# Kernel optimization log

Measured on AMD Instinct MI355X. Metric: run time of the kernel, lower is better.

The kernel has to match this reference:

```python
import math
import jax
import jax.numpy as jnp
from jax import lax

D_MODEL = 1024
BATCH = 8
SEQ = 8192
DEPTH = 1
DEC_BATCH = 32
DEC_SEQ = 64
PAST_LEN = 4096

CHUNK = 64
Q_BLOCK = 128
D_MIX = D_MODEL
D_ATTN = D_MIX // 2
D_SSM = D_MIX - D_ATTN
N_HEADS = 8
QK_NOPE = 64
QK_ROPE = 32
V_DIM = D_ATTN // N_HEADS
KV_LORA = 256
Q_LORA = 768
ROPE_THETA = 10000.0
SSM_GROUP = 16
N_SSM_GROUPS = D_SSM // SSM_GROUP
SSM_STATE = 64
D_FF = 4 * D_MODEL
D_IN = Q_LORA + KV_LORA + QK_ROPE + D_SSM
SPLITS = (Q_LORA, Q_LORA + KV_LORA, Q_LORA + KV_LORA + QK_ROPE)
SOFTMAX_SCALE = (QK_NOPE + QK_ROPE) ** -0.5
EPS = 1e-6
NEG_INF = -1e30


def rmsnorm(x, g):
    xf = x.astype(jnp.float32)
    y = xf * lax.rsqrt(jnp.mean(xf * xf, axis=-1, keepdims=True) + EPS)
    return (y * g.astype(jnp.float32)).astype(x.dtype)


def apply_rope(x, pos):
    rdim = x.shape[-1]
    half = rdim // 2
    inv_freq = ROPE_THETA ** (-(jnp.arange(half, dtype=jnp.float32) * 2.0) / rdim)
    ang = pos.astype(jnp.float32)[:, None] * inv_freq[None, :]
    cos = jnp.cos(ang)[None, :, None, :]
    sin = jnp.sin(ang)[None, :, None, :]
    xf = x.astype(jnp.float32)
    x1, x2 = xf[..., :half], xf[..., half:]
    return jnp.concatenate([x1 * cos - x2 * sin, x1 * sin + x2 * cos], axis=-1).astype(x.dtype)


def chunk_attention(q, k, v, q_pos, k_pos):
    s = jnp.einsum("bqhd,bkhd->bhqk", q, k, preferred_element_type=jnp.float32) * SOFTMAX_SCALE
    visible = (k_pos[None, :] // CHUNK) <= (q_pos[:, None] // CHUNK)
    s = jnp.where(visible[None, None], s, NEG_INF)
    p = jax.nn.softmax(s, axis=-1)
    return jnp.einsum("bhqk,bkhd->bqhd", p.astype(v.dtype), v)


def mla_attention(q, k, v, q_pos, k_pos):
    bsz, t = q.shape[0], q.shape[1]
    if t <= Q_BLOCK:
        return chunk_attention(q, k, v, q_pos, k_pos)
    nb = t // Q_BLOCK
    qb = q.reshape(bsz, nb, Q_BLOCK, N_HEADS, q.shape[-1]).transpose(1, 0, 2, 3, 4)
    pb = q_pos.reshape(nb, Q_BLOCK)
    ob = lax.map(lambda args: chunk_attention(args[0], k, v, args[1], k_pos), (qb, pb))
    return ob.transpose(1, 0, 2, 3, 4).reshape(bsz, t, N_HEADS, V_DIM)


def s5_discretize(a_re, a_im, log_step):
    dt = jnp.exp(log_step.astype(jnp.float32))[:, None]
    lr, li = a_re.astype(jnp.float32), a_im.astype(jnp.float32)
    mag = jnp.exp(lr * dt)
    lb_re, lb_im = mag * jnp.cos(li * dt), mag * jnp.sin(li * dt)
    nr, ni = lb_re - 1.0, lb_im
    den = lr * lr + li * li
    coef_re = (nr * lr + ni * li) / den
    coef_im = (ni * lr - nr * li) / den
    return lb_re, lb_im, coef_re, coef_im


def _ssm_combine(e1, e2):
    a1r, a1i, b1r, b1i = e1
    a2r, a2i, b2r, b2i = e2
    return (a1r * a2r - a1i * a2i,
            a1r * a2i + a1i * a2r,
            a2r * b1r - a2i * b1i + b2r,
            a2r * b1i + a2i * b1r + b2i)


def s5_mixer(u, h0_re, h0_im, a_re, a_im, log_step, b_re, b_im, c_re, c_im, d_skip, w_glu):
    bsz, t, _ = u.shape
    f32 = jnp.float32
    lb_re, lb_im, coef_re, coef_im = s5_discretize(a_re, a_im, log_step)
    uf = u.astype(f32).reshape(bsz, t, N_SSM_GROUPS, SSM_GROUP)
    bu_re = jnp.einsum("btgp,gnp->btgn", uf, b_re.astype(f32))
    bu_im = jnp.einsum("btgp,gnp->btgn", uf, b_im.astype(f32))
    x_re = coef_re * bu_re - coef_im * bu_im
    x_im = coef_re * bu_im + coef_im * bu_re
    h0r, h0i = h0_re.astype(f32), h0_im.astype(f32)
    x_re = x_re.at[:, 0].add(lb_re * h0r - lb_im * h0i)
    x_im = x_im.at[:, 0].add(lb_re * h0i + lb_im * h0r)
    shape = (1, t, N_SSM_GROUPS, SSM_STATE)
    a_r = jnp.broadcast_to(lb_re, shape)
    a_i = jnp.broadcast_to(lb_im, shape)
    _, _, h_re, h_im = lax.associative_scan(_ssm_combine, (a_r, a_i, x_re, x_im), axis=1)
    y = (jnp.einsum("btgn,gpn->btgp", h_re, c_re.astype(f32))
         - jnp.einsum("btgn,gpn->btgp", h_im, c_im.astype(f32))
         + d_skip.astype(f32).reshape(N_SSM_GROUPS, SSM_GROUP) * uf)
    y = jax.nn.gelu(y.reshape(bsz, t, D_SSM))
    y = y * jax.nn.sigmoid(y @ w_glu.astype(f32))
    return y.astype(u.dtype), h_re[:, -1].astype(h0_re.dtype), h_im[:, -1].astype(h0_im.dtype)


def hybrid_layer(x, pos, past_latent, past_k_rope, past_pos, h0_re, h0_im,
                 g_mix, w_in, g_q_a, w_q_up, g_kv_a, w_kv_up, a_re, a_im, log_step,
                 b_re, b_im, c_re, c_im, d_skip, w_glu, g_attn_out, g_ssm_out, w_out,
                 g_mlp, w_up, w_down):
    bsz, t, _ = x.shape
    xn = rmsnorm(x, g_mix)
    c_q, c_kv, k_pe, u = jnp.split(xn @ w_in, SPLITS, axis=-1)
    q = (rmsnorm(c_q, g_q_a) @ w_q_up).reshape(bsz, t, N_HEADS, QK_NOPE + QK_ROPE)
    q = jnp.concatenate([q[..., :QK_NOPE], apply_rope(q[..., QK_NOPE:], pos)], axis=-1)
    latent = rmsnorm(c_kv, g_kv_a)
    k_rope = apply_rope(k_pe[:, :, None, :], pos)[:, :, 0, :]
    if past_latent is None:
        all_latent, all_k_rope, k_pos = latent, k_rope, pos
    else:
        all_latent = jnp.concatenate([past_latent, latent], axis=1)
        all_k_rope = jnp.concatenate([past_k_rope, k_rope], axis=1)
        k_pos = jnp.concatenate([past_pos, pos], axis=0)
    tk = all_latent.shape[1]
    kv = (all_latent @ w_kv_up).reshape(bsz, tk, N_HEADS, QK_NOPE + V_DIM)
    k = jnp.concatenate(
        [kv[..., :QK_NOPE], jnp.broadcast_to(all_k_rope[:, :, None, :], (bsz, tk, N_HEADS, QK_ROPE))],
        axis=-1)
    v = kv[..., QK_NOPE:]
    attn = mla_attention(q, k, v, pos, k_pos).reshape(bsz, t, D_ATTN)
    ssm, h_re, h_im = s5_mixer(u, h0_re, h0_im, a_re, a_im, log_step,
                               b_re, b_im, c_re, c_im, d_skip, w_glu)
    mixed = jnp.concatenate([rmsnorm(attn, g_attn_out), rmsnorm(ssm, g_ssm_out)], axis=-1) @ w_out
    h = x + mixed
    hn = rmsnorm(h, g_mlp)
    h = h + jnp.square(jax.nn.relu(hn @ w_up)) @ w_down
    return h, latent, k_rope, h_re, h_im


def setup_inputs(seed: int = 0) -> dict:
    key = jax.random.key(seed)
    ks = jax.random.split(key, 32)
    f32 = jnp.float32
    nrm = lambda k, shape, scale: jax.random.normal(k, shape, f32) * scale
    gain = lambda k, shape: 1.0 + 0.01 * jax.random.normal(k, shape, f32)
    L, G, N, P = DEPTH, N_SSM_GROUPS, SSM_STATE, SSM_GROUP
    n_idx = jnp.arange(N, dtype=f32)
    a_re = -0.5 + 0.01 * jax.random.normal(ks[6], (L, G, N), f32)
    a_im = math.pi * n_idx[None, None, :] + 0.01 * jax.random.normal(ks[7], (L, G, N), f32)
    log_step = jax.random.uniform(ks[8], (L, G), f32, math.log(1e-3), math.log(1e-1))
    return {
        "x_prompt": nrm(ks[0], (BATCH, SEQ, D_MODEL), 1.0),
        "x_sample": nrm(ks[1], (DEC_BATCH, DEC_SEQ, D_MODEL), 1.0),
        "cache_kv_latent": nrm(ks[2], (L, DEC_BATCH, PAST_LEN, KV_LORA), 1.0),
        "cache_k_rope": nrm(ks[3], (L, DEC_BATCH, PAST_LEN, QK_ROPE), 1.0),
        "state_ssm_re": nrm(ks[4], (L, DEC_BATCH, G, N), 0.5),
        "state_ssm_im": nrm(ks[5], (L, DEC_BATCH, G, N), 0.5),
        "g_mix": gain(ks[9], (L, D_MODEL)),
        "w_in": nrm(ks[10], (L, D_MODEL, D_IN), D_MODEL ** -0.5),
        "g_q_a": gain(ks[11], (L, Q_LORA)),
        "w_q_up": nrm(ks[12], (L, Q_LORA, N_HEADS * (QK_NOPE + QK_ROPE)), Q_LORA ** -0.5),
        "g_kv_a": gain(ks[13], (L, KV_LORA)),
        "w_kv_up": nrm(ks[14], (L, KV_LORA, N_HEADS * (QK_NOPE + V_DIM)), KV_LORA ** -0.5),
        "a_re": a_re,
        "a_im": a_im,
        "log_step": log_step,
        "b_re": nrm(ks[15], (L, G, N, P), (2 * P) ** -0.5),
        "b_im": nrm(ks[16], (L, G, N, P), (2 * P) ** -0.5),
        "c_re": nrm(ks[17], (L, G, P, N), N ** -0.5),
        "c_im": nrm(ks[18], (L, G, P, N), N ** -0.5),
        "d_skip": nrm(ks[19], (L, D_SSM), 1.0),
        "w_glu": nrm(ks[20], (L, D_SSM, D_SSM), D_SSM ** -0.5),
        "g_attn_out": gain(ks[21], (L, D_ATTN)),
        "g_ssm_out": gain(ks[22], (L, D_SSM)),
        "w_out": nrm(ks[23], (L, D_MIX, D_MODEL), D_MIX ** -0.5),
        "g_mlp": gain(ks[24], (L, D_MODEL)),
        "w_up": nrm(ks[25], (L, D_MODEL, D_FF), D_MODEL ** -0.5),
        "w_down": nrm(ks[26], (L, D_FF, D_MODEL), D_FF ** -0.5),
        "g_final": gain(ks[27], (D_MODEL,)),
    }


def reference(x_prompt, x_sample, cache_kv_latent, cache_k_rope, state_ssm_re, state_ssm_im,
              g_mix, w_in, g_q_a, w_q_up, g_kv_a, w_kv_up, a_re, a_im, log_step,
              b_re, b_im, c_re, c_im, d_skip, w_glu, g_attn_out, g_ssm_out, w_out,
              g_mlp, w_up, w_down, g_final):
    layer_weights = (g_mix, w_in, g_q_a, w_q_up, g_kv_a, w_kv_up, a_re, a_im, log_step,
                     b_re, b_im, c_re, c_im, d_skip, w_glu, g_attn_out, g_ssm_out, w_out,
                     g_mlp, w_up, w_down)

    def trunk(x, pos, past_latent, past_k_rope, past_pos, h0_re, h0_im):
        lat_out, kr_out, hr_out, hi_out = [], [], [], []
        for layer in range(DEPTH):
            w_l = [w[layer] for w in layer_weights]
            x, lat, kr, hr, hi = hybrid_layer(
                x, pos,
                None if past_latent is None else past_latent[layer],
                None if past_k_rope is None else past_k_rope[layer],
                past_pos, h0_re[layer], h0_im[layer], *w_l)
            lat_out.append(lat)
            kr_out.append(kr)
            hr_out.append(hr)
            hi_out.append(hi)
        return (rmsnorm(x, g_final), jnp.stack(lat_out), jnp.stack(kr_out),
                jnp.stack(hr_out), jnp.stack(hi_out))

    bp, tp = x_prompt.shape[0], x_prompt.shape[1]
    pos_p = jnp.arange(tp, dtype=jnp.int32)
    h0p = jnp.zeros((DEPTH, bp, N_SSM_GROUPS, SSM_STATE), state_ssm_re.dtype)
    y_prompt, lat_p, kr_p, hr_p, hi_p = trunk(x_prompt, pos_p, None, None, None, h0p, h0p)

    past = cache_kv_latent.shape[2]
    ts = x_sample.shape[1]
    past_pos = jnp.arange(past, dtype=jnp.int32)
    pos_s = past + jnp.arange(ts, dtype=jnp.int32)
    y_sample, lat_s, kr_s, hr_s, hi_s = trunk(x_sample, pos_s, cache_kv_latent, cache_k_rope,
                                              past_pos, state_ssm_re, state_ssm_im)
    return (y_prompt, y_sample, lat_p, kr_p, hr_p, hi_p, lat_s, kr_s, hr_s, hi_s)
```

## Files before the change

kernel.hip:

```cpp
#include <hip/hip_runtime.h>
#include <hip/hip_cooperative_groups.h>
#include <stdint.h>
#include <cstdio>
namespace cg = cooperative_groups;
#define DI __device__ __forceinline__

typedef unsigned short bf16_t;
typedef short bf16x8 __attribute__((ext_vector_type(8)));
typedef float f32x16 __attribute__((ext_vector_type(16)));
typedef float f32x4 __attribute__((ext_vector_type(4)));
typedef unsigned u32x4 __attribute__((ext_vector_type(4)));
typedef unsigned u32x2 __attribute__((ext_vector_type(2)));

constexpr int NTP = 65536, NTS = 2048, NT = NTP + NTS, NK = NTP + 32 * 4160;
constexpr int SKS = 4160;
constexpr size_t OFF_Y = 0;
constexpr size_t OFF_LATP = (size_t)NT * 1024;
constexpr size_t OFF_KRP = OFF_LATP + (size_t)NTP * 256;
constexpr size_t OFF_HRP = OFF_KRP + (size_t)NTP * 32;
constexpr size_t OFF_HIP = OFF_HRP + 8 * 32 * 64;
constexpr size_t OFF_LATS = OFF_HIP + 8 * 32 * 64;
constexpr size_t OFF_KRS = OFF_LATS + (size_t)NTS * 256;
constexpr size_t OFF_HRS = OFF_KRS + (size_t)NTS * 32;
constexpr size_t OFF_HIS = OFF_HRS + 32 * 32 * 64;
constexpr size_t VT_S_OFF = (size_t)8 * 512 * 8192;
constexpr float EPS = 1e-6f;
constexpr int LDS_BYTES = 67584;
constexpr int NPHASE = 10;
constexpr int AQT = 1, NQQ = 128 / (4 / (64 / (32 * AQT)));

struct Params {
  const float* in[28];
  float* out;
  bf16_t *WinT, *WqT, *WkT, *WvT, *WgT, *WoT, *WuT, *WdT, *BbT, *CcT;
  float2 *lam, *lam64, *rope;
  float *rstd_x, *cq_part, *ckv_part, *attn_part, *ssm_part, *h_part, *out_part;
  int* counters;
  float2 *E, *S;
  bf16_t *Kn, *Vt, *Q, *latb, *krb, *ub, *ssm_y, *mix, *xb, *cq, *hb, *act;
  float* ckv_raw;
  int ph_lo, ph_hi;
};

DI int tid() { int t = __builtin_amdgcn_workitem_id_x(); asm volatile("" : "+v"(t)); return t; }
typedef __bf16 nbf16x2 __attribute__((ext_vector_type(2)));
typedef float f32x2 __attribute__((ext_vector_type(2)));
DI unsigned pk_bf16(float lo, float hi) { f32x2 v = {lo, hi}; return __builtin_bit_cast(unsigned, __builtin_convertvector(v, nbf16x2)); }
DI bf16_t f2bf(float x) { return (bf16_t)(pk_bf16(x, 0.f) & 0xffffu); }
DI float bf2f(bf16_t v) { return __uint_as_float(((unsigned)v) << 16); }
DI int crow(int i, int hh) { return (i & 3) + 8 * (i >> 2) + 4 * hh; }
DI const float* xrow(const Params& p, int row) { return row < NTP ? p.in[0] + (size_t)row * 1024 : p.in[1] + (size_t)(row - NTP) * 1024; }
DI int pos_of(int row) { return row < NTP ? (row & 8191) : 4096 + ((row - NTP) & 63); }
DI int kr_of(int row) { return row < NTP ? row : NTP + ((row - NTP) >> 6) * SKS + 4096 + ((row - NTP) & 63); }
#define MFMA32(a, b, c) __builtin_amdgcn_mfma_f32_32x32x16_bf16((a), (b), (c), 0, 0, 0)
#define MFMA16(a, b, c) __builtin_amdgcn_mfma_f32_16x16x32_bf16((a), (b), (c), 0, 0, 0)

DI void sincos_d(double x, double& s4, double& c4) {
  double k = rint(x * 0.15915494309189535);
  double rr = fma(-k, 6.283185307179586, x);
  rr = fma(-k, 2.4492935982947064e-16, rr);
  double y = rr * 0.25, y2 = y * y;
  double s = y * (1 - y2 / 6 * (1 - y2 / 20 * (1 - y2 / 42 * (1 - y2 / 72 * (1 - y2 / 110 * (1 - y2 / 156 * (1 - y2 / 210)))))));
  double c = 1 - y2 / 2 * (1 - y2 / 12 * (1 - y2 / 30 * (1 - y2 / 56 * (1 - y2 / 90 * (1 - y2 / 132 * (1 - y2 / 182))))));
  double s2 = 2 * s * c, c2 = 1 - 2 * s * s;
  s4 = 2 * s2 * c2; c4 = 1 - 2 * s2 * s2;
}

DI void gemm_core(const bf16_t* __restrict__ A, int lda, const bf16_t* __restrict__ B, int ldb, int nk,
                  int m0, int n0, char* lds, f32x16 (&acc)[2][2], int midk, const float* ratio) {
  const int t = tid(), lane = t & 63, wid = t >> 6, wm = wid >> 1, wn = wid & 1;
  const int r = lane & 31, hh = lane >> 5;
  const int lc = t & 7, lr = t >> 3;
  const unsigned woff = lr * 128 + ((lc ^ ((lr >> 1) & 7)) << 4);
  const bf16_t* ga = A + (size_t)(m0 + lr) * lda + lc * 8;
  const bf16_t* gb = B + (size_t)(n0 + lr) * ldb + lc * 8;
  char* sA = lds; char* sB = lds + 32768;
  u32x4 ra[4], rb[4];
#pragma unroll
  for (int i = 0; i < 4; ++i) { ra[i] = *(const u32x4*)(ga + (size_t)(32 * i) * lda); rb[i] = *(const u32x4*)(gb + (size_t)(32 * i) * ldb); }
#pragma unroll
  for (int i = 0; i < 4; ++i) { *(u32x4*)(sA + woff + i * 4096) = ra[i]; *(u32x4*)(sB + woff + i * 4096) = rb[i]; }
#pragma unroll
  for (int a = 0; a < 2; ++a)
#pragma unroll
    for (int b = 0; b < 2; ++b)
#pragma unroll
      for (int i = 0; i < 16; ++i) acc[a][b][i] = 0.f;
  __syncthreads();
  const int rsw = (r >> 1) & 7;
  const unsigned aoff = (wm * 64 + r) * 128, boff = (wn * 64 + r) * 128;
  for (int kt = 0; kt < nk; ++kt) {
    const int cur = kt & 1;
    const bool more = (kt + 1 < nk);
    if (more) {
      const bf16_t* ga2 = ga + (kt + 1) * 64; const bf16_t* gb2 = gb + (kt + 1) * 64;
#pragma unroll
      for (int i = 0; i < 4; ++i) { ra[i] = *(const u32x4*)(ga2 + (size_t)(32 * i) * lda); rb[i] = *(const u32x4*)(gb2 + (size_t)(32 * i) * ldb); }
    }
    if (midk && kt == midk) {
#pragma unroll
      for (int mt = 0; mt < 2; ++mt)
      { const float f = ratio[wm * 64 + mt * 32 + r];
#pragma unroll
        for (int i = 0; i < 16; ++i) { acc[mt][0][i] *= f; acc[mt][1][i] *= f; } }
    }
    const char* cA = sA + cur * 16384; const char* cB = sB + cur * 16384;
#pragma unroll
    for (int ks = 0; ks < 4; ++ks) {
      const unsigned co = (((ks * 2 + hh) ^ rsw) << 4);
      const bf16x8 a0 = *(const bf16x8*)(cA + aoff + co), a1 = *(const bf16x8*)(cA + aoff + 4096 + co);
// ... 204 lines not shown
#pragma unroll
      for (int mt = 0; mt < 2; ++mt) {
        const int rl = wm * 64 + mt * 32 + r, row = m0 + rl;
        const float sc = rs[rl];
        float ss = 0.f;
#pragma unroll
        for (int nt = 0; nt < 2; ++nt)
#pragma unroll
          for (int i4 = 0; i4 < 4; ++i4) {
            const float v0 = acc[mt][nt][4 * i4] * sc, v1 = acc[mt][nt][4 * i4 + 1] * sc, v2 = acc[mt][nt][4 * i4 + 2] * sc, v3 = acc[mt][nt][4 * i4 + 3] * sc;
            ss += v0 * v0 + v1 * v1 + v2 * v2 + v3 * v3;
            const int col = n0 + wn * 64 + nt * 32 + 8 * i4 + 4 * hh;
            if (tn < 6) { u32x2 w; w.x = pk_bf16(v0, v1); w.y = pk_bf16(v2, v3); *(u32x2*)(p.cq + (size_t)row * 768 + col) = w; }
            else { f32x4 w = {v0, v1, v2, v3}; *(f32x4*)(p.ckv_raw + (size_t)row * 256 + (col - 768)) = w; }
          }
        ss += __shfl_xor(ss, 32);
        if (hh == 0) { if (tn < 6) p.cq_part[(size_t)row * 12 + tn * 2 + wn] = ss; else p.ckv_part[(size_t)row * 4 + (tn - 6) * 2 + wn] = ss; }
      }
    } else if (tn < 12) {
#pragma unroll
      for (int mt = 0; mt < 2; ++mt) {
        const int rl = wm * 64 + mt * 32 + r, row = m0 + rl;
        const float sc = rs[rl];
#pragma unroll
        for (int nt = 0; nt < 2; ++nt)
#pragma unroll
          for (int i4 = 0; i4 < 4; ++i4) {
            u32x2 w; w.x = pk_bf16(acc[mt][nt][4 * i4] * sc, acc[mt][nt][4 * i4 + 1] * sc); w.y = pk_bf16(acc[mt][nt][4 * i4 + 2] * sc, acc[mt][nt][4 * i4 + 3] * sc);
            *(u32x2*)(p.ub + (size_t)row * 512 + (n0 - 1024) + wn * 64 + nt * 32 + 8 * i4 + 4 * hh) = w;
          }
      }
    } else if (wn == 0) {
#pragma unroll
      for (int mt = 0; mt < 2; ++mt) {
        const int rl = wm * 64 + mt * 32 + r, row = m0 + rl;
        const float sc = rs[rl];
        float* dst = row < NTP ? p.out + OFF_KRP + (size_t)row * 32 : p.out + OFF_KRS + (size_t)(row - NTP) * 32;
        bf16_t* dkb = p.krb + (size_t)kr_of(row) * 32;
        const float* rp = (const float*)(p.rope + pos_of(row) * 16);
#pragma unroll
        for (int ih = 0; ih < 2; ++ih) {
          const int j0 = 8 * ih + 4 * hh;
          const f32x4 c01 = *(const f32x4*)(rp + 2 * j0), c23 = *(const f32x4*)(rp + 2 * j0 + 4);
          const float cc[4] = {c01[0], c01[2], c23[0], c23[2]}, sn[4] = {c01[1], c01[3], c23[1], c23[3]};
          f32x4 o1, o2;
#pragma unroll
          for (int jj = 0; jj < 4; ++jj) {
            const float x1 = acc[mt][0][4 * ih + jj] * sc, x2 = acc[mt][0][8 + 4 * ih + jj] * sc;
            o1[jj] = x1 * cc[jj] - x2 * sn[jj]; o2[jj] = x1 * sn[jj] + x2 * cc[jj];
          }
          *(f32x4*)(dst + j0) = o1; *(f32x4*)(dst + 16 + j0) = o2;
          u32x2 w1, w2; w1.x = pk_bf16(o1[0], o1[1]); w1.y = pk_bf16(o1[2], o1[3]); w2.x = pk_bf16(o2[0], o2[1]); w2.y = pk_bf16(o2[2], o2[3]);
          *(u32x2*)(dkb + j0) = w1; *(u32x2*)(dkb + 16 + j0) = w2;
        }
      }
    }
    }

    };
    gemm_stream(p.xb, 1024, p.WinT, 1024, 16, lds, 0, tile_fn, rs_fn, epi);
  }
}

DI void ssm_chunk(const Params& p, int row0, int g, float& hr, float& hi, bool write_y, char* lds_w) {
  const int lane = tid() & 63, r = lane & 31, hh = lane >> 5;
  const float2 lm = p.lam[g * 64 + lane];
  bf16x8 bfr[4];
#pragma unroll
  for (int nt = 0; nt < 4; ++nt) bfr[nt] = *(const bf16x8*)(p.BbT + (size_t)(g * 128 + nt * 32 + r) * 16 + hh * 8);
  const int fr = lane & 15, fq = lane >> 4;
  bf16x8 cfr[4];
#pragma unroll
  for (int ks = 0; ks < 4; ++ks) cfr[ks] = *(const bf16x8*)(p.CcT + (size_t)(g * 16 + fr) * 128 + ks * 32 + fq * 8);
  const float dsk = p.in[19][g * 16 + fr];
#pragma unroll 1
  for (int sub = 0; sub < 2; ++sub) {
    const int rb = row0 + sub * 32;
    const bf16x8 uf = *(const bf16x8*)(p.ub + (size_t)(rb + r) * 512 + g * 16 + hh * 8);
    f32x16 z; for (int i = 0; i < 16; ++i) z[i] = 0.f;
    const f32x16 x0 = MFMA32(uf, bfr[0], z), x1 = MFMA32(uf, bfr[1], z), x2 = MFMA32(uf, bfr[2], z), x3 = MFMA32(uf, bfr[3], z);
    float xr0[16], xr1[16], xi0[16], xi1[16];
#pragma unroll
    for (int i = 0; i < 16; ++i) {
      const float sre = hh ? x0[i] : x1[i];
      const float rre = __shfl_xor(sre, 32);
      const float sim = hh ? x2[i] : x3[i];
      const float rim = __shfl_xor(sim, 32);
      xr0[i] = hh ? rre : x0[i]; xr1[i] = hh ? x1[i] : rre;
      xi0[i] = hh ? rim : x2[i]; xi1[i] = hh ? x3[i] : rim;
    }
    bf16_t* Hs = (bf16_t*)lds_w;
#pragma unroll
    for (int m = 0; m < 4; ++m) {
#pragma unroll
      for (int half = 0; half < 2; ++half) {
#pragma unroll
        for (int jj = 0; jj < 4; ++jj) {
          const int i = 4 * m + jj, tt = 8 * m + 4 * half + jj;
          const float xr = half ? xr1[i] : xr0[i], xi = half ? xi1[i] : xi0[i];
          const float nr = lm.x * hr - lm.y * hi + xr;
          const float ni = lm.x * hi + lm.y * hr + xi;
          hr = nr; hi = ni;
          if (write_y) { Hs[tt * 136 + lane] = f2bf(hr); Hs[tt * 136 + 64 + lane] = f2bf(hi); }
        }
      }
    }
    if (write_y) {
      asm volatile("s_waitcnt lgkmcnt(0)" ::: "memory");
      __builtin_amdgcn_wave_barrier();
#pragma unroll
      for (int mt = 0; mt < 2; ++mt) {
        f32x4 y = {0.f, 0.f, 0.f, 0.f};
#pragma unroll
        for (int ks = 0; ks < 4; ++ks) {
          const bf16x8 hf = *(const bf16x8*)(Hs + (mt * 16 + fr) * 136 + ks * 32 + fq * 8);
          y = MFMA16(hf, cfr[ks], y);
        }
#pragma unroll
        for (int j = 0; j < 4; ++j) {
          const int row = rb + mt * 16 + fq * 4 + j;
          const float u = bf2f(p.ub[(size_t)row * 512 + g * 16 + fr]);
          const float v = y[j] + dsk * u;
          const float zz = 0.7978845608028654f * (v + 0.044715f * v * v * v);
          const float th = 1.f - 2.f / (__expf(2.f * zz) + 1.f);
          p.ssm_y[(size_t)row * 512 + g * 16 + fr] = f2bf(0.5f * v * (1.f + th));
        }
      }
      asm volatile("s_waitcnt lgkmcnt(0)" ::: "memory");
      __builtin_amdgcn_wave_barrier();
    }
  }
}

DI void phase2(const Params& p, char* lds) {
  const int lane = tid() & 63, wid = tid() >> 6;
  const int nb = gridDim.x, bid = blockIdx.x;
  for (int row = bid * 4 + wid; row < NT; row += nb * 4) {
    const f32x4 v = *(const f32x4*)(p.ckv_raw + (size_t)row * 256 + lane * 4);
    const f32x4 pp = *(const f32x4*)(p.ckv_part + (size_t)row * 4);
    const float rstd = rsqrtf((pp[0] + pp[1] + pp[2] + pp[3]) * (1.f / 256.f) + EPS);
    const f32x4 g = *(const f32x4*)(p.in[10] + lane * 4);
    f32x4 o; o[0] = v[0] * rstd * g[0]; o[1] = v[1] * rstd * g[1]; o[2] = v[2] * rstd * g[2]; o[3] = v[3] * rstd * g[3];
    float* dst = row < NTP ? p.out + OFF_LATP + (size_t)row * 256 : p.out + OFF_LATS + (size_t)(row - NTP) * 256;
    *(f32x4*)(dst + lane * 4) = o;
    u32x2 w; w.x = pk_bf16(o[0], o[1]); w.y = pk_bf16(o[2], o[3]);
    *(u32x2*)(p.latb + (size_t)kr_of(row) * 256 + lane * 4) = w;
  }
  for (int it = bid * 4 + wid; it < 8 * 128 * 32; it += nb * 4) {
    const int g = it & 31, c = (it >> 5) & 127, b = it >> 12;
    float hr = 0.f, hi = 0.f;
    ssm_chunk(p, b * 8192 + c * 64, g, hr, hi, false, lds + wid * 8704);
    p.E[(size_t)it * 64 + lane] = make_float2(hr, hi);
  }
  float* rs = (float*)(lds + 65536);
  {
    auto tile_fn = [&](int j, int& m0, int& n0) -> bool { const int li = (int)(blockIdx.x >> 3) + j * (int)(gridDim.x >> 3); const int ti_ = li / 6, tj_ = li - ti_ * 6; const int tbig = ti_ * 8 + (int)(blockIdx.x & 7); if (tbig >= 528) return false; m0 = tbig * 128; n0 = tj_ * 128; return true; };
    auto rs_fn = [&](int m0, int t) -> float2 { float sm = 0.f; for (int q = 0; q < 3; ++q) { const f32x4 v = *(const f32x4*)(p.cq_part + (size_t)(m0 + t) * 12 + 4 * q); sm += (v[0] + v[1]) + (v[2] + v[3]); } return make_float2(rsqrtf(sm * (1.f / 768.f) + EPS), 0.f); };
    auto epi = [&](f32x16 (&acc)[2][2], int m0, int n0, const float* rs) {
    const int tn = n0 >> 7; (void)tn;
    EPI_IDS
    const float qs = 0.10206207261596577f * 1.4426950408889634f;
#pragma unroll
    for (int mt = 0; mt < 2; ++mt) {
      const int rl = wm * 64 + mt * 32 + r, row = m0 + rl;
      const float sc = rs[rl] * qs;
      const float* rp = (const float*)(p.rope + pos_of(row) * 16);
#pragma unroll
      for (int nt = 0; nt < 2; ++nt) {
        const int cb = n0 + wn * 64 + nt * 32;
        bf16_t* qd = p.Q + (size_t)row * 768 + cb;
        if ((cb % 96) == 64) {
#pragma unroll
// ... 303 lines not shown
  }
  __syncthreads();
  for (int it = bid * 4 + wid; it < 8 * 128 * 32 + 1024; it += nb * 4) {
    if (it < 8 * 128 * 32) {
      const int g = it & 31, c = (it >> 5) & 127, b = it >> 12;
      const float2 s0 = p.S[(size_t)it * 64 + lane];
      float hr = s0.x, hi = s0.y;
      ssm_chunk(p, b * 8192 + c * 64, g, hr, hi, true, lds + wid * 8704);
      if (c == 127) { p.out[OFF_HRP + (size_t)(b * 32 + g) * 64 + lane] = hr; p.out[OFF_HIP + (size_t)(b * 32 + g) * 64 + lane] = hi; }
    } else {
      const int j = it - 8 * 128 * 32, g = j & 31, b = j >> 5;
      float hr = p.in[4][(size_t)(b * 32 + g) * 64 + lane], hi = p.in[5][(size_t)(b * 32 + g) * 64 + lane];
      ssm_chunk(p, NTP + b * 64, g, hr, hi, true, lds + wid * 8704);
      p.out[OFF_HRS + (size_t)(b * 32 + g) * 64 + lane] = hr; p.out[OFF_HIS + (size_t)(b * 32 + g) * 64 + lane] = hi;
    }
  }
}

DI void phase5(const Params& p, char* lds) {
  {
    auto tile_fn = [&](int j, int& m0, int& n0) -> bool { const int li = (int)(blockIdx.x >> 3) + j * (int)(gridDim.x >> 3); const int ti_ = li / 4, tj_ = li - ti_ * 4; const int tbig = ti_ * 8 + (int)(blockIdx.x & 7); if (tbig >= 528) return false; m0 = tbig * 128; n0 = tj_ * 128; return true; };
    auto rs_fn = [&](int m0, int t) -> float2 { return make_float2(0.f, 0.f); };
    auto epi = [&](f32x16 (&acc)[2][2], int m0, int n0, const float* rs) {
    const int tn = n0 >> 7; (void)tn;
    { EPI_IDS
#pragma unroll
    for (int mt = 0; mt < 2; ++mt) {
      const int row = m0 + wm * 64 + mt * 32 + r;
      float ss = 0.f;
#pragma unroll
      for (int nt = 0; nt < 2; ++nt)
#pragma unroll
        for (int i4 = 0; i4 < 4; ++i4) {
          const int col = n0 + wn * 64 + nt * 32 + 8 * i4 + 4 * hh;
          const u32x2 yv = *(const u32x2*)(p.ssm_y + (size_t)row * 512 + col);
          const float y0 = __uint_as_float(yv.x << 16), y1 = __uint_as_float(yv.x & 0xffff0000u), y2 = __uint_as_float(yv.y << 16), y3 = __uint_as_float(yv.y & 0xffff0000u);
          const float o0 = y0 / (1.f + __expf(-acc[mt][nt][4 * i4])), o1 = y1 / (1.f + __expf(-acc[mt][nt][4 * i4 + 1]));
          const float o2 = y2 / (1.f + __expf(-acc[mt][nt][4 * i4 + 2])), o3 = y3 / (1.f + __expf(-acc[mt][nt][4 * i4 + 3]));
          ss += o0 * o0 + o1 * o1 + o2 * o2 + o3 * o3;
          u32x2 w; w.x = pk_bf16(o0, o1); w.y = pk_bf16(o2, o3);
          *(u32x2*)(p.mix + (size_t)row * 1024 + 512 + col) = w;
        }
      ss += __shfl_xor(ss, 32);
      if (hh == 0) p.ssm_part[(size_t)row * 8 + tn * 2 + wn] = ss;
    }
    }

    };
    gemm_stream(p.ssm_y, 512, p.WgT, 512, 8, lds, 0, tile_fn, rs_fn, epi);
  }
}

DI void phase6(const Params& p, char* lds) {
  float* rsS = (float*)(lds + 65536); float* ratio = rsS + 128;
  const int xb_ = blockIdx.x & 7, xl_ = blockIdx.x >> 3, nbx_ = gridDim.x >> 3;
  for (int j = 0;; ++j) {
    const int li6 = xl_ + j * nbx_, tm = (li6 >> 3) * 8 + xb_, tn = li6 & 7, m0 = tm * 128, n0 = tn * 128;
    if (tm >= 528) break;
    __syncthreads();
    if (tid() < 128) {
      const int t = tid(); const int row = m0 + t; float sa = 0.f, sb = 0.f;
      for (int j = 0; j < 8; ++j) { sa += p.attn_part[(size_t)row * 8 + j]; sb += p.ssm_part[(size_t)row * 8 + j]; }
      const float ra = rsqrtf(sa * (1.f / 512.f) + EPS), rb = rsqrtf(sb * (1.f / 512.f) + EPS);
      rsS[t] = rb; ratio[t] = ra / rb;
    }
    f32x16 acc[2][2];
    gemm_core(p.mix, 1024, p.WoT, 1024, 16, m0, n0, lds, acc, 8, ratio);
    { EPI_IDS
#pragma unroll
    for (int mt = 0; mt < 2; ++mt) {
      const int rl = wm * 64 + mt * 32 + r, row = m0 + rl;
      const float sc = rsS[rl];
      const float* xr = xrow(p, row);
      float ss = 0.f;
#pragma unroll
      for (int nt = 0; nt < 2; ++nt)
#pragma unroll
        for (int i4 = 0; i4 < 4; ++i4) {
          const int col = n0 + wn * 64 + nt * 32 + 8 * i4 + 4 * hh;
          const f32x4 xv = *(const f32x4*)(xr + col);
          f32x4 hv;
#pragma unroll
          for (int jj = 0; jj < 4; ++jj) { hv[jj] = xv[jj] + acc[mt][nt][4 * i4 + jj] * sc; ss += hv[jj] * hv[jj]; }
          *(f32x4*)(p.out + OFF_Y + (size_t)row * 1024 + col) = hv;
          u32x2 w; w.x = pk_bf16(hv[0], hv[1]); w.y = pk_bf16(hv[2], hv[3]);
          *(u32x2*)(p.hb + (size_t)row * 1024 + col) = w;
        }
      ss += __shfl_xor(ss, 32);
      if (hh == 0) p.h_part[(size_t)row * 16 + tn * 2 + wn] = ss;
    }
    }
  }
}

DI void phase7(const Params& p, char* lds) {
  float* rs = (float*)(lds + 65536);
  const int xb_ = blockIdx.x & 7, xl_ = blockIdx.x >> 3, nbx_ = gridDim.x >> 3;
  {
    auto tile_fn = [&](int j, int& m0, int& n0) -> bool { const int tm = j * (nbx_ >> 2) + (xl_ >> 2); if (tm >= 528) return false; m0 = tm * 128; n0 = (xb_ * 4 + (xl_ & 3)) * 128; return true; };
    auto rs_fn = [&](int m0, int t) -> float2 { float sm = 0.f; for (int q = 0; q < 4; ++q) { const f32x4 v = *(const f32x4*)(p.h_part + (size_t)(m0 + t) * 16 + 4 * q); sm += (v[0] + v[1]) + (v[2] + v[3]); } return make_float2(rsqrtf(sm * (1.f / 1024.f) + EPS), 0.f); };
    auto epi = [&](f32x16 (&acc)[2][2], int m0, int n0, const float* rs) {
    const int tn = n0 >> 7; (void)tn;
    { EPI_IDS
#pragma unroll
    for (int mt = 0; mt < 2; ++mt) {
      const int rl = wm * 64 + mt * 32 + r, row = m0 + rl;
      const float sc = rs[rl];
#pragma unroll
      for (int nt = 0; nt < 2; ++nt)
#pragma unroll
        for (int i4 = 0; i4 < 4; ++i4) {
          float v[4];
#pragma unroll
          for (int jj = 0; jj < 4; ++jj) { const float a = fmaxf(acc[mt][nt][4 * i4 + jj] * sc, 0.f); v[jj] = a * a; }
          u32x2 w; w.x = pk_bf16(v[0], v[1]); w.y = pk_bf16(v[2], v[3]);
          { const int col = n0 + wn * 64 + nt * 32 + 8 * i4 + 4 * hh;
            *(u32x2*)(p.act + (((size_t)(row >> 7) * 64 + (col >> 6)) * 128 + (row & 127)) * 64 + (col & 63)) = w; }
        }
    }
    }

    };
    gemm_stream(p.hb, 1024, p.WuT, 1024, 16, lds, 0, tile_fn, rs_fn, epi);
  }
}

DI void phase8(const Params& p, char* lds) {
  const int xb_ = blockIdx.x & 7, xl_ = blockIdx.x >> 3, nbx_ = gridDim.x >> 3;
  {
    auto tile_fn = [&](int j, int& m0, int& n0) -> bool { const int li = (int)(blockIdx.x >> 3) + j * (int)(gridDim.x >> 3); const int ti_ = li / 8, tj_ = li - ti_ * 8; const int tbig = ti_ * 8 + (int)(blockIdx.x & 7); if (tbig >= 528) return false; m0 = tbig * 128; n0 = tj_ * 128; return true; };
    auto rs_fn = [&](int m0, int t) -> float2 { return make_float2(0.f, 0.f); };
    auto epi = [&](f32x16 (&acc)[2][2], int m0, int n0, const float* rs) {
    const int tn = n0 >> 7; (void)tn;
    { EPI_IDS
#pragma unroll
    for (int mt = 0; mt < 2; ++mt) {
      const int row = m0 + wm * 64 + mt * 32 + r;
      float ss = 0.f;
#pragma unroll
      for (int nt = 0; nt < 2; ++nt)
#pragma unroll
        for (int i4 = 0; i4 < 4; ++i4) {
          float* yp = p.out + OFF_Y + (size_t)row * 1024 + n0 + wn * 64 + nt * 32 + 8 * i4 + 4 * hh;
          f32x4 ov = *(const f32x4*)yp;
#pragma unroll
          for (int jj = 0; jj < 4; ++jj) { ov[jj] += acc[mt][nt][4 * i4 + jj]; ss += ov[jj] * ov[jj]; }
          *(f32x4*)yp = ov;
          if (i4 == 1 || i4 == 3) __builtin_amdgcn_sched_barrier(0);
        }
      ss += __shfl_xor(ss, 32);
      if (hh == 0) p.out_part[(size_t)row * 16 + tn * 2 + wn] = ss;
    }
    }

    };
    gemm_stream<true>(p.act, 4096, p.WdT, 4096, 64, lds, 0, tile_fn, rs_fn, epi);
  }
}

DI void phase9(const Params& p) {
  const int t = tid(), lane = t & 63, wid = t >> 6;
  for (int row = blockIdx.x * 4 + wid; row < NT; row += gridDim.x * 4) {
    float s = 0.f;
    for (int j = 0; j < 16; ++j) s += p.out_part[(size_t)row * 16 + j];
    const float rstd = rsqrtf(s * (1.f / 1024.f) + EPS);
    float* y = p.out + OFF_Y + (size_t)row * 1024;
#pragma unroll
    for (int j = 0; j < 4; ++j) {
      f32x4 v = *(const f32x4*)(y + lane * 4 + 256 * j);
      const f32x4 g = *(const f32x4*)(p.in[27] + lane * 4 + 256 * j);
      v[0] *= rstd * g[0]; v[1] *= rstd * g[1]; v[2] *= rstd * g[2]; v[3] *= rstd * g[3];
      *(f32x4*)(y + lane * 4 + 256 * j) = v;
    }
  }
}

DI void grid_barrier(unsigned* cnt, unsigned target) {
  asm volatile("s_waitcnt vmcnt(0)" ::: "memory");
  __syncthreads();
  if (tid() == 0) {
    __builtin_amdgcn_fence(__ATOMIC_RELEASE, "agent");
    asm volatile("s_waitcnt vmcnt(0)" ::: "memory");
    __hip_atomic_fetch_add(cnt, 1u, __ATOMIC_RELAXED, __HIP_MEMORY_SCOPE_AGENT);
    while (__hip_atomic_load(cnt, __ATOMIC_RELAXED, __HIP_MEMORY_SCOPE_AGENT) < target) __builtin_amdgcn_s_sleep(2);
  }
  __syncthreads();
  __builtin_amdgcn_fence(__ATOMIC_ACQUIRE, "agent");
  asm volatile("s_waitcnt vmcnt(0)" ::: "memory");
}

template <bool COOP>
__global__ void __launch_bounds__(256, 2) mega(Params p) {
  __shared__ __attribute__((aligned(16))) char lds[LDS_BYTES];
  for (int ph = p.ph_lo; ph < p.ph_hi; ++ph) {
#ifdef ONLY_PHASE
    if (ph != ONLY_PHASE) continue;
#endif
    switch (ph) {
      case 0: phase0(p, lds); break;
      case 1: phase1(p, lds); break;
      case 2: phase2(p, lds); break;
      case 3: phase3(p, lds); break;
      case 4: phase4(p, lds, 0); break;
      case 5: phase5(p, lds); break;
      case 6: phase6(p, lds); break;
      case 7: phase7(p, lds); break;
      case 8: phase8(p, lds); break;
      default: phase9(p); break;
    }
#ifdef DOUBLE_PHASE
    if (ph == DOUBLE_PHASE) {
      __syncthreads();
      switch (ph) { case 0: phase0(p, lds); break; case 1: phase1(p, lds); break; case 2: phase2(p, lds); break; case 3: phase3(p, lds); break; case 4: phase4(p, lds, 1); break;
                    case 5: phase5(p, lds); break; case 6: phase6(p, lds); break; case 7: phase7(p, lds); break; default: break; }
    }
#endif
    if (COOP) { if (ph + 1 < p.ph_hi) { if (ph == 0) cg::this_grid().sync(); else grid_barrier((unsigned*)p.counters + 32, (unsigned)ph * gridDim.x); } }
  }
}

static size_t al256(size_t x) { return (x + 255) & ~(size_t)255; }

extern "C" void kernel_launch(void* const* d_in, const int* in_sizes, int n_in, void* d_out, int out_size, void* d_ws, size_t ws_size, hipStream_t stream) {
  Params p{};
  for (int i = 0; i < 28; ++i) p.in[i] = (const float*)d_in[i];
  p.out = (float*)d_out;
  char* base = (char*)d_ws; size_t off = 0;
  auto take = [&](size_t bytes) { char* q = base + off; off = al256(off + bytes); return q; };
  p.WinT = (bf16_t*)take((size_t)1664 * 1024 * 2);
  p.WqT = (bf16_t*)take((size_t)768 * 768 * 2);
  p.WkT = (bf16_t*)take((size_t)512 * 256 * 2);
  p.WvT = (bf16_t*)take((size_t)512 * 256 * 2);
  p.WgT = (bf16_t*)take((size_t)512 * 512 * 2);
  p.WoT = (bf16_t*)take((size_t)1024 * 1024 * 2);
  p.WuT = (bf16_t*)take((size_t)4096 * 1024 * 2);
  p.WdT = (bf16_t*)take((size_t)1024 * 4096 * 2);
  p.BbT = (bf16_t*)take((size_t)32 * 128 * 16 * 2);
  p.CcT = (bf16_t*)take((size_t)32 * 16 * 128 * 2);
  p.lam = (float2*)take(2048 * 8);
  p.lam64 = (float2*)take(2048 * 8);
  p.rope = (float2*)take((size_t)8192 * 16 * 8);
  p.rstd_x = (float*)take((size_t)NT * 4);
  p.cq_part = (float*)take((size_t)NT * 12 * 4);
  p.ckv_part = (float*)take((size_t)NT * 4 * 4);
  p.attn_part = (float*)take((size_t)NT * 8 * 4);
  p.ssm_part = (float*)take((size_t)NT * 8 * 4);
  p.h_part = (float*)take((size_t)NT * 16 * 4);
  p.out_part = (float*)take((size_t)NT * 16 * 4);
  p.counters = (int*)take(256);
  p.E = (float2*)take((size_t)8 * 128 * 32 * 64 * 8);
  p.S = (float2*)take((size_t)8 * 128 * 32 * 64 * 8);
  const size_t a0 = off;
  p.Kn = (bf16_t*)take((size_t)NK * 512 * 2);
  const size_t aVt = off;
  p.Vt = (bf16_t*)take((size_t)NK * 512 * 2);
  p.Q = (bf16_t*)take((size_t)NT * 768 * 2);
  p.latb = (bf16_t*)take((size_t)NK * 256 * 2);
  p.krb = (bf16_t*)take((size_t)NK * 32 * 2);
  p.ub = (bf16_t*)take((size_t)NT * 512 * 2);
  const size_t aSsmY = off;
  p.ssm_y = (bf16_t*)take((size_t)NT * 512 * 2);
  p.mix = (bf16_t*)take((size_t)NT * 1024 * 2);
  const size_t total = off;
  p.xb = (bf16_t*)(base + a0);
  p.cq = (bf16_t*)(base + aVt);
  p.ckv_raw = (float*)(base + aVt + al256((size_t)NT * 768 * 2));
  p.act = (bf16_t*)(base + a0);
  const size_t aHb = a0 + al256((size_t)NT * 4096 * 2);
  p.hb = (bf16_t*)(base + aHb);
  if (aHb + (size_t)NT * 1024 * 2 > aSsmY || total > ws_size) { fprintf(stderr, "workspace layout error: total %zu ws %zu\n", total, ws_size); return; }

  const int MULTI = 0;
  hipMemsetAsync(p.counters, 0, 256, stream);
  if (MULTI) {
    for (int ph = 0; ph < NPHASE; ++ph) {
      p.ph_lo = ph; p.ph_hi = ph + 1;
      hipLaunchKernelGGL(mega<false>, dim3(512), dim3(256), 0, stream, p);
    }
  } else {
    static int grid_blocks = 0;
    if (!grid_blocks) {
      int dev = 0, cus = 0, per_cu = 0;
      hipGetDevice(&dev);
      hipDeviceGetAttribute(&cus, hipDeviceAttributeMultiprocessorCount, dev);
      hipOccupancyMaxActiveBlocksPerMultiprocessor(&per_cu, mega<true>, 256, 0);
      grid_blocks = cus * per_cu;
    }
    p.ph_lo = 0; p.ph_hi = NPHASE;
    void* args[] = {&p};
    hipError_t e = hipLaunchCooperativeKernel((void*)mega<true>, dim3(grid_blocks), dim3(256), args, 0, stream);
    if (e != hipSuccess) fprintf(stderr, "cooperative launch failed: %s (grid %d)\n", hipGetErrorString(e), grid_blocks);
  }
}
```

Measured before the change: 5.225 ms.

## Add hierarchical per-XCD grid barrier, permlane32 swap, drop fp32 residual store

Result: faster. 4.739 ms (-9.3%).

```diff
diff --git a/kernel.hip b/kernel.hip
--- a/kernel.hip
+++ b/kernel.hip
@@ -25,7 +25,7 @@
 constexpr size_t OFF_HIS = OFF_HRS + 32 * 32 * 64;
 constexpr size_t VT_S_OFF = (size_t)8 * 512 * 8192;
 constexpr float EPS = 1e-6f;
-constexpr int LDS_BYTES = 67584;
+constexpr int LDS_BYTES = 67600;
 constexpr int NPHASE = 10;
 constexpr int AQT = 1, NQQ = 128 / (4 / (64 / (32 * AQT)));
 
@@ -396,12 +396,10 @@
     float xr0[16], xr1[16], xi0[16], xi1[16];
 #pragma unroll
     for (int i = 0; i < 16; ++i) {
-      const float sre = hh ? x0[i] : x1[i];
-      const float rre = __shfl_xor(sre, 32);
-      const float sim = hh ? x2[i] : x3[i];
-      const float rim = __shfl_xor(sim, 32);
-      xr0[i] = hh ? rre : x0[i]; xr1[i] = hh ? x1[i] : rre;
-      xi0[i] = hh ? rim : x2[i]; xi1[i] = hh ? x3[i] : rim;
+      const auto re = __builtin_amdgcn_permlane32_swap(__float_as_uint(x0[i]), __float_as_uint(x1[i]), false, false);
+      const auto im = __builtin_amdgcn_permlane32_swap(__float_as_uint(x2[i]), __float_as_uint(x3[i]), false, false);
+      xr0[i] = __uint_as_float(re[0]); xr1[i] = __uint_as_float(re[1]);
+      xi0[i] = __uint_as_float(im[0]); xi1[i] = __uint_as_float(im[1]);
     }
     bf16_t* Hs = (bf16_t*)lds_w;
 #pragma unroll
@@ -871,7 +869,6 @@
           f32x4 hv;
 #pragma unroll
           for (int jj = 0; jj < 4; ++jj) { hv[jj] = xv[jj] + acc[mt][nt][4 * i4 + jj] * sc; ss += hv[jj] * hv[jj]; }
-          *(f32x4*)(p.out + OFF_Y + (size_t)row * 1024 + col) = hv;
           u32x2 w; w.x = pk_bf16(hv[0], hv[1]); w.y = pk_bf16(hv[2], hv[3]);
           *(u32x2*)(p.hb + (size_t)row * 1024 + col) = w;
         }
@@ -931,7 +928,8 @@
 #pragma unroll
         for (int i4 = 0; i4 < 4; ++i4) {
           float* yp = p.out + OFF_Y + (size_t)row * 1024 + n0 + wn * 64 + nt * 32 + 8 * i4 + 4 * hh;
-          f32x4 ov = *(const f32x4*)yp;
+          const u32x2 hq = *(const u32x2*)(p.hb + (size_t)row * 1024 + n0 + wn * 64 + nt * 32 + 8 * i4 + 4 * hh);
+          f32x4 ov = {__uint_as_float(hq.x << 16), __uint_as_float(hq.x & 0xffff0000u), __uint_as_float(hq.y << 16), __uint_as_float(hq.y & 0xffff0000u)};
 #pragma unroll
           for (int jj = 0; jj < 4; ++jj) { ov[jj] += acc[mt][nt][4 * i4 + jj]; ss += ov[jj] * ov[jj]; }
           *(f32x4*)yp = ov;
@@ -978,9 +976,78 @@
   asm volatile("s_waitcnt vmcnt(0)" ::: "memory");
 }
 
+#define XB_TMO      128
+#define XB_XCNT(j)  (256  + 64 * (j))
+#define XB_XSUB(j)  (1280 + 64 * (j))
+#define XB_XGEN(j)  (2304 + 64 * (j))
+#define XB_TOP      3328
+#define XB_TOPGEN   3392
+#define XCD_BAR_WORDS 3456
+#define XB_SPIN_CAP (1u << 22)
+#define LAS __attribute__((address_space(3)))
+DI unsigned xb_ld(unsigned* p)              { return __hip_atomic_load(p, __ATOMIC_RELAXED, __HIP_MEMORY_SCOPE_AGENT); }
+DI unsigned xb_add(unsigned* p, unsigned v) { return __hip_atomic_fetch_add(p, v, __ATOMIC_RELAXED, __HIP_MEMORY_SCOPE_AGENT); }
+DI unsigned xb_xcc_id() { return (unsigned)__builtin_amdgcn_s_getreg((3 << 11) | 20) & 0xFu; }
+#define XB_SPIN(cond, bar) do { unsigned _sp = 0; while (cond) { __builtin_amdgcn_s_sleep(1); \
+    if ((++_sp & 255u) == 0u) { if (xb_ld(&(bar)[XB_TMO])) break; if (_sp > XB_SPIN_CAP) { atomicAdd(&(bar)[XB_TMO], 1u); break; } } } } while (0)
+struct XcdBarrier { unsigned* bar; unsigned x; volatile LAS unsigned* st; };
+DI XcdBarrier xcd_barrier_post(unsigned* bar, volatile LAS unsigned* st) {
+  XcdBarrier b; b.bar = bar; b.x = xb_xcc_id(); b.st = st;
+  if (tid() == 0) (void)xb_add(&bar[XB_XCNT(b.x)], 1u);
+  return b;
+}
+DI void xcd_barrier_complete(unsigned* bar, unsigned x, unsigned& nloc, unsigned& nx) {
+  const unsigned G = gridDim.x * gridDim.y * gridDim.z;
+  unsigned sum, cnt, mine, sp = 0u;
+  for (;;) {
+    sum = 0u; cnt = 0u; mine = 0u;
+#pragma unroll
+    for (unsigned j = 0; j < 16; ++j) { const unsigned c = xb_ld(&bar[XB_XCNT(j)]); sum += c; cnt += (c > 0u) ? 1u : 0u; mine = (j == x) ? c : mine; }
+    if (sum == G) break;
+    __builtin_amdgcn_s_sleep(1);
+    if ((++sp & 255u) == 0u) { if (xb_ld(&bar[XB_TMO])) break; if (sp > XB_SPIN_CAP) { atomicAdd(&bar[XB_TMO], 1u); break; } }
+  }
+  nloc = mine > 0u ? mine : 1u; nx = cnt > 0u ? cnt : 1u;
+}
+DI void xcd_barrier(const XcdBarrier& b) {
+  asm volatile("s_waitcnt vmcnt(0)" ::: "memory");
+  __syncthreads();
+  if (tid() == 0) {
+    unsigned* bar = b.bar;
+    __builtin_amdgcn_s_waitcnt(0);
+    unsigned nloc = b.st[0], nx = b.st[1];
+    if (nloc == 0u) { xcd_barrier_complete(bar, b.x, nloc, nx); b.st[0] = nloc; b.st[1] = nx; }
+    const unsigned old = xb_add(&bar[XB_XSUB(b.x)], 1u);
+    const unsigned gen = old / nloc;
+    if (old + 1u == (gen + 1u) * nloc) {
+      __builtin_amdgcn_fence(__ATOMIC_RELEASE, "agent");
+      asm volatile("s_waitcnt vmcnt(0)" ::: "memory");
+      const unsigned og = xb_add(&bar[XB_TOP], 1u);
+      const unsigned tg = og / nx;
+      if (og + 1u == (tg + 1u) * nx) xb_add(&bar[XB_TOPGEN], 1u);
+      else XB_SPIN(xb_ld(&bar[XB_TOPGEN]) == tg, bar);
+      __builtin_amdgcn_fence(__ATOMIC_ACQUIRE, "agent");
+      xb_add(&bar[XB_XGEN(b.x)], 1u);
+      asm volatile("s_waitcnt vmcnt(0)" ::: "memory");
+    } else {
+      XB_SPIN(xb_ld(&bar[XB_XGEN(b.x)]) == gen, bar);
+      __builtin_amdgcn_fence(__ATOMIC_ACQUIRE, "agent");
+      asm volatile("s_waitcnt vmcnt(0)" ::: "memory");
+    }
+  }
+  __syncthreads();
+}
+
 template <bool COOP>
 __global__ void __launch_bounds__(256, 2) mega(Params p) {
   __shared__ __attribute__((aligned(16))) char lds[LDS_BYTES];
+  XcdBarrier xb{};
+  if (COOP) {
+    volatile LAS unsigned* st = (volatile LAS unsigned*)(lds + 67584);
+    if (tid() == 0) { st[0] = 0u; st[1] = 0u; }
+    __syncthreads();
+    xb = xcd_barrier_post((unsigned*)p.counters + 64, st);
+  }
   for (int ph = p.ph_lo; ph < p.ph_hi; ++ph) {
 #ifdef ONLY_PHASE
     if (ph != ONLY_PHASE) continue;
@@ -1004,7 +1071,7 @@
                     case 5: phase5(p, lds); break; case 6: phase6(p, lds); break; case 7: phase7(p, lds); break; default: break; }
     }
 #endif
-    if (COOP) { if (ph + 1 < p.ph_hi) { if (ph == 0) cg::this_grid().sync(); else grid_barrier((unsigned*)p.counters + 32, (unsigned)ph * gridDim.x); } }
+    if (COOP) { if (ph + 1 < p.ph_hi) { if (ph == 0) cg::this_grid().sync(); else xcd_barrier(xb); } }
   }
 }
 
@@ -1036,7 +1103,7 @@
   p.ssm_part = (float*)take((size_t)NT * 8 * 4);
   p.h_part = (float*)take((size_t)NT * 16 * 4);
   p.out_part = (float*)take((size_t)NT * 16 * 4);
-  p.counters = (int*)take(256);
+  p.counters = (int*)take(16384);
   p.E = (float2*)take((size_t)8 * 128 * 32 * 64 * 8);
   p.S = (float2*)take((size_t)8 * 128 * 32 * 64 * 8);
   const size_t a0 = off;
@@ -1060,7 +1127,7 @@
   if (aHb + (size_t)NT * 1024 * 2 > aSsmY || total > ws_size) { fprintf(stderr, "workspace layout error: total %zu ws %zu\n", total, ws_size); return; }
 
   const int MULTI = 0;
-  hipMemsetAsync(p.counters, 0, 256, stream);
+  hipMemsetAsync(p.counters, 0, 16384, stream);
   if (MULTI) {
     for (int ph = 0; ph < NPHASE; ++ph) {
       p.ph_lo = ph; p.ph_hi = ph + 1;
```
